# Optimization experiments

Measured on AMD Instinct MI355X. Metric: run time of the kernel, lower is better.

The kernel has to match this reference:

```python
"""One layer of a bidirectional hybrid encoder trunk (Hymba-style parallel head groups).

Layer (pre-RMSNorm, plain residual adds):
  x = x + 1/2 * SwiGLU_1(RMSNorm(x))                      macaron half-step FFN
  h = RMSNorm(x); P = h @ w_in                             single combined input projection
      P[:, :, :1536]  -> Hyena group   (v, x1, x2; 512 channels = 8 channel groups of 64)
      P[:, :, 1536:]  -> attention group (q, k, v; 8 heads x 64)
  y_hy = x2 * (H2 * (x1 * (H1 * v)))                       order-2 Hyena, bidirectional long convs
  y_at = mixture of dilated sliding-window attentions with ALiBi, merged by softmax denominators
  x = x + concat(RMSNorm(y_hy), RMSNorm(y_at)) @ w_out     single output projection
  x = x + 1/2 * SwiGLU_2(RMSNorm(x))                      macaron half-step FFN
  out = RMSNorm(x)
Input x: (BATCH, SEQ, D_MODEL) float32. Output: (BATCH, SEQ, D_MODEL).
"""
import math
import jax, jax.numpy as jnp
from jax import lax
import numpy as np

D_MODEL = 1024
BATCH = 8
SEQ = 2048
DEPTH = 1

D_MIX = D_MODEL
D_HYENA = D_MIX // 2
D_ATTN = D_MIX - D_HYENA
HEAD_DIM = 64
N_HEADS = D_ATTN // HEAD_DIM
HYENA_ORDER = 2
SHORT_CONV = 3
FILTER_EMB = 33
FILTER_BANDS = (FILTER_EMB - 1) // 2
FILTER_WIDTH = 64
N_DIRS = 2
DECAY_TARGET = 1e-2
FAST_DECAY_PCT = 0.3
SLOW_DECAY_PCT = 1.5
DILATED_PATTERNS = ((128, 1), (512, 4), (2048, 16))
D_FF = 2816
RMS_EPS = 1e-6
NEG_INF = -1e30


def rmsnorm(x, g):
    xf = x.astype(jnp.float32)
    y = xf * lax.rsqrt(jnp.mean(xf * xf, axis=-1, keepdims=True) + RMS_EPS)
    return (y * g.astype(jnp.float32)).astype(x.dtype)


def swiglu(h, w_gate, w_up, w_down):
    return (jax.nn.silu(h @ w_gate) * (h @ w_up)) @ w_down


def alibi_slopes():
    return jnp.asarray(np.array([2.0 ** (-8.0 * (i + 1) / N_HEADS) for i in range(N_HEADS)], np.float32))


def short_conv(u, w, b):
    L = u.shape[1]
    r = SHORT_CONV // 2
    up = jnp.pad(u, ((0, 0), (r, r), (0, 0)))
    y = b
    for i in range(SHORT_CONV):
        y = y + up[:, i:i + L] * w[i]
    return y


def hyena_filters(L, fw1, fb1, fw2, fb2, fw3, fb3, fw_out, f_freq):
    t = jnp.linspace(0.0, 1.0, L, dtype=jnp.float32)[:, None]
    w = 2.0 * math.pi * jnp.arange(L, dtype=jnp.float32)[:, None] / L
    f = jnp.linspace(1e-4, FILTER_BANDS - 1, FILTER_BANDS, dtype=jnp.float32)[None, :]
    z = jnp.concatenate([t, jnp.cos(f * w), -jnp.sin(f * w)], axis=-1)
    freq = f_freq.astype(jnp.float32)
    h = jnp.sin(freq * (z @ fw1.astype(jnp.float32) + fb1.astype(jnp.float32)))
    h = jnp.sin(freq * (h @ fw2.astype(jnp.float32) + fb2.astype(jnp.float32)))
    h = jnp.sin(freq * (h @ fw3.astype(jnp.float32) + fb3.astype(jnp.float32)))
    k = (h @ fw_out.astype(jnp.float32)).reshape(L, HYENA_ORDER, N_DIRS, D_HYENA)
    max_decay = math.log(DECAY_TARGET) / FAST_DECAY_PCT
    min_decay = math.log(DECAY_TARGET) / SLOW_DECAY_PCT
    deltas = jnp.linspace(min_decay, max_decay, D_HYENA, dtype=jnp.float32)
    decay = jnp.exp(-t * jnp.abs(deltas)[None, :])
    return k * decay[:, None, None, :]


def bidir_long_conv(u, h_fwd, h_bwd, skip):
    L = u.shape[1]
    h_full = jnp.concatenate([h_fwd, jnp.zeros_like(h_fwd[:1]), h_bwd[:0:-1]], axis=0)
    Hf = jnp.fft.rfft(h_full, axis=0)
    U = jnp.fft.rfft(u, n=2 * L, axis=1)
    y = jnp.fft.irfft(U * Hf[None], n=2 * L, axis=1)[:, :L]
    return y + u * skip


def hyena_mixer(u3, conv_w, conv_b, fw1, fb1, fw2, fb2, fw3, fb3, fw_out, f_freq, f_skip):
    L = u3.shape[1]
    u = short_conv(u3.astype(jnp.float32), conv_w.astype(jnp.float32), conv_b.astype(jnp.float32))
    v, x1, x2 = jnp.split(u, 3, axis=-1)
    filt = hyena_filters(L, fw1, fb1, fw2, fb2, fw3, fb3, fw_out, f_freq)
    skip = f_skip.astype(jnp.float32)
    z = v
    for o, gate in enumerate((x1, x2)):
        z = gate * bidir_long_conv(z, filt[:, o, 0], filt[:, o, 1], skip[o])
    return z


def dilated_window_attention(q, k, v, window, dilation, slopes):
    B, S, H, Dh = q.shape
    R = window // (2 * dilation)
    Lsub = S // dilation
    nblk = -(-Lsub // R)
    Lp = nblk * R

    def to_sub(a):
        return a.reshape(B, Lsub, dilation, H, Dh).transpose(0, 2, 3, 1, 4)

    qs, ks, vs = to_sub(q), to_sub(k), to_sub(v)
    qs = jnp.pad(qs, ((0, 0), (0, 0), (0, 0), (0, Lp - Lsub), (0, 0)))
    pad_kv = ((0, 0), (0, 0), (0, 0), (R, Lp - Lsub + R), (0, 0))
    ks, vs = jnp.pad(ks, pad_kv), jnp.pad(vs, pad_kv)
    qb = qs.reshape(B, dilation, H, nblk, R, Dh)

    def band(a):
        ab = a.reshape(B, dilation, H, nblk + 2, R, Dh)
        return jnp.concatenate([ab[:, :, :, :nblk], ab[:, :, :, 1:nblk + 1], ab[:, :, :, 2:]], axis=4)

    kb, vb = band(ks), band(vs)
    scores = jnp.einsum('bdhnqc,bdhnkc->bdhnqk', qb, kb) / math.sqrt(Dh)
    qi = jnp.arange(nblk)[:, None, None] * R + jnp.arange(R)[None, :, None]
    kj = jnp.arange(nblk)[:, None, None] * R + jnp.arange(3 * R)[None, None, :] - R
    rel = kj - qi
    valid = (jnp.abs(rel) <= R) & (kj >= 0) & (kj < Lsub)
    alibi = -slopes[:, None, None, None] * (dilation * jnp.abs(rel)).astype(jnp.float32)[None]
    scores = jnp.where(valid, scores + alibi[None, None], NEG_INF)
    m = jnp.max(scores, axis=-1, keepdims=True)
    p = jnp.exp(scores - m)
    den = jnp.sum(p, axis=-1, keepdims=True)
    out = jnp.einsum('bdhnqk,bdhnkc->bdhnqc', p, vb) / den
    lse = (m + jnp.log(den))[..., 0]
    out = out.reshape(B, dilation, H, Lp, Dh)[:, :, :, :Lsub].transpose(0, 3, 1, 2, 4).reshape(B, S, H, Dh)
    lse = lse.reshape(B, dilation, H, Lp)[..., :Lsub].transpose(0, 3, 1, 2).reshape(B, S, H)
    return out, lse


def dilated_attention_mixer(a3):
    B, S, _ = a3.shape
    a3 = a3.astype(jnp.float32)
    q, k, v = [t.reshape(B, S, N_HEADS, HEAD_DIM) for t in jnp.split(a3, 3, axis=-1)]
    slopes = alibi_slopes()
    outs, lses = [], []
    for window, dilation in DILATED_PATTERNS:
        o, l = dilated_window_attention(q, k, v, window, dilation, slopes)
        outs.append(o)
        lses.append(l)
    wts = jax.nn.softmax(jnp.stack(lses, axis=0), axis=0)
    out = jnp.sum(wts[..., None] * jnp.stack(outs, axis=0), axis=0)
    return out.reshape(B, S, D_ATTN)


def setup_inputs(seed: int = 0) -> dict:
    key = jax.random.key(seed)
    ks = jax.random.split(key, 32)
    f32 = jnp.float32
    nrm = lambda k, shape, s: jax.random.normal(k, shape, f32) * s
    gain = lambda k, n: 1.0 + 0.02 * jax.random.normal(k, (n,), f32)
    D, F = D_MODEL, D_FF
    return {
        "x": jax.random.normal(ks[0], (BATCH, SEQ, D), f32),
        "ffn1_norm_g": gain(ks[1], D),
        "ffn1_w_gate": nrm(ks[2], (D, F), D ** -0.5),
        "ffn1_w_up": nrm(ks[3], (D, F), D ** -0.5),
        "ffn1_w_down": nrm(ks[4], (F, D), F ** -0.5),
        "mix_norm_g": gain(ks[5], D),
        "w_in": nrm(ks[6], (D, 3 * D_HYENA + 3 * D_ATTN), D ** -0.5),
        "hy_conv_w": nrm(ks[7], (SHORT_CONV, 3 * D_HYENA), SHORT_CONV ** -0.5),
        "hy_conv_b": nrm(ks[8], (3 * D_HYENA,), 0.02),
        "hy_filt_w1": nrm(ks[9], (FILTER_EMB, FILTER_WIDTH), FILTER_EMB ** -0.5),
        "hy_filt_b1": nrm(ks[10], (FILTER_WIDTH,), 0.1),
        "hy_filt_w2": nrm(ks[11], (FILTER_WIDTH, FILTER_WIDTH), FILTER_WIDTH ** -0.5),
        "hy_filt_b2": nrm(ks[12], (FILTER_WIDTH,), 0.1),
        "hy_filt_w3": nrm(ks[13], (FILTER_WIDTH, FILTER_WIDTH), FILTER_WIDTH ** -0.5),
        "hy_filt_b3": nrm(ks[14], (FILTER_WIDTH,), 0.1),
        "hy_filt_w_out": nrm(ks[15], (FILTER_WIDTH, HYENA_ORDER * N_DIRS * D_HYENA), 0.1 * FILTER_WIDTH ** -0.5),
        "hy_filt_freq": 1.0 + 0.1 * jax.random.normal(ks[16], (FILTER_WIDTH,), f32),
        "hy_filt_skip": nrm(ks[17], (HYENA_ORDER, D_HYENA), 0.5),
        "hy_out_norm_g": gain(ks[18], D_HYENA),
        "attn_out_norm_g": gain(ks[19], D_ATTN),
        "w_out": nrm(ks[20], (D_MIX, D), D_MIX ** -0.5),
        "ffn2_norm_g": gain(ks[21], D),
        "ffn2_w_gate": nrm(ks[22], (D, F), D ** -0.5),
        "ffn2_w_up": nrm(ks[23], (D, F), D ** -0.5),
        "ffn2_w_down": nrm(ks[24], (F, D), F ** -0.5),
        "final_norm_g": gain(ks[25], D),
    }


def reference(x, ffn1_norm_g, ffn1_w_gate, ffn1_w_up, ffn1_w_down, mix_norm_g, w_in,
              hy_conv_w, hy_conv_b, hy_filt_w1, hy_filt_b1, hy_filt_w2, hy_filt_b2,
              hy_filt_w3, hy_filt_b3, hy_filt_w_out, hy_filt_freq, hy_filt_skip,
              hy_out_norm_g, attn_out_norm_g, w_out, ffn2_norm_g, ffn2_w_gate, ffn2_w_up,
              ffn2_w_down, final_norm_g):
    for _ in range(DEPTH):
        x = x + 0.5 * swiglu(rmsnorm(x, ffn1_norm_g), ffn1_w_gate, ffn1_w_up, ffn1_w_down)
        h = rmsnorm(x, mix_norm_g)
        proj = h @ w_in
        y_hy = hyena_mixer(proj[..., :3 * D_HYENA], hy_conv_w, hy_conv_b,
                           hy_filt_w1, hy_filt_b1, hy_filt_w2, hy_filt_b2,
                           hy_filt_w3, hy_filt_b3, hy_filt_w_out, hy_filt_freq, hy_filt_skip)
        y_at = dilated_attention_mixer(proj[..., 3 * D_HYENA:])
        y = jnp.concatenate([rmsnorm(y_hy, hy_out_norm_g), rmsnorm(y_at, attn_out_norm_g)], axis=-1)
        x = x + (y.astype(x.dtype) @ w_out)
        x = x + 0.5 * swiglu(rmsnorm(x, ffn2_norm_g), ffn2_w_gate, ffn2_w_up, ffn2_w_down)
    return rmsnorm(x, final_norm_g)
```

## Files before the change

kernel.hip:

```cpp
#include <hip/hip_runtime.h>
#include <hip/hip_cooperative_groups.h>
#include <cstdio>
#include <cstdint>
namespace cg = cooperative_groups;
namespace pg8 {
#define PG8_LAS __attribute__((address_space(3)))
typedef unsigned short bf16_t;
typedef short bf16x8 __attribute__((ext_vector_type(8)));
typedef float f32x4 __attribute__((ext_vector_type(4)));
typedef unsigned u32x4 __attribute__((ext_vector_type(4)));
constexpr int BM = 256, BK = 64, HALF = 128, HTB = HALF * BK * 2  , STAGE_BYTES = 8 * HTB, NXCD = 8, WGM = 8;

__host__ __device__ __forceinline__ int lds_byte(int r, int c) { const int st = (r >> 4) * 2 + (c >> 5), rr = r & 15, cc = c & 31, ob = rr * 64 + cc * 2; return st * 1024 + (ob ^ (((ob >> 9) & 1) << 5)); }
__host__ __device__ __forceinline__ void stage_rc(int b, int& R, int& C) { const int st = b / 1024, sb = b % 1024, swz = sb ^ (((sb >> 9) & 1) << 5); R = (st >> 1) * 16 + swz / 64; C = (st & 1) * 32 + (swz % 64) / 2; }
__host__ __device__ __forceinline__ int perm32(int rho) { const int n = rho >> 4, i = rho & 15; return 8 * (i >> 2) + 4 * n + (i & 3); }

struct Unit { int pm, pn, z; };
struct Gemm { const bf16_t* A; const bf16_t* Bt; int M, N, K; const bf16_t* A2; const bf16_t* Bt2; };

struct StaticOrder {
    int nM, nN, nwg, G, c;
    __host__ __device__ void init(int M, int N, int G_, int c_) { nM = M / BM; nN = N / BM; nwg = nM * nN; G = G_; c = c_; }
    __host__ __device__ bool next(int i, Unit& u) const {
        const long L = (long)i * G + c; if (L >= nwg) return false;
// ... 301 lines not shown
        { float a = b3;
#pragma unroll
          for (int i = 0; i < 64; ++i) a += hb[i] * w3l[i * 64 + j];
          H3[pos * 64 + j] = sinf(fq * a); }
        __syncthreads();
    }
}
__device__ __forceinline__ void filt_stage2(const Params& p, LAS unsigned char* lds, int tid) {
    LAS float* wl = (LAS float*)lds;
    const float* H3 = (const float*)(p.ws + WS_H3); bf16* G = (bf16*)(p.ws + WS_G);
    const int e = tid & 7, ps = tid >> 3;
    for (int cb = blockIdx.x; cb < 256; cb += gridDim.x) {
        const int col = 8 * cb + e, o = col >> 10, dir = (col >> 9) & 1, c = col & 511;
        __syncthreads();
        wl[(tid & 7) * 64 + (tid >> 3)] = p.in[I_FWO][(size_t)(tid >> 3) * 2048 + 8 * cb + (tid & 7)];
        __syncthreads();
        const float ad = 3.0701134573253943f + (float)c * ((15.350567286626972f - 3.0701134573253943f) / 511.0f);
        bf16* gp = G + (size_t)(c * 2 + o) * 4096;
        const LAS f32x4* wv = (const LAS f32x4*)(wl + e * 64);
#pragma unroll 1
        for (int k = 0; k < 32; ++k) {
            const int pos = 64 * k + ps; const f32x4* hr = (const f32x4*)(H3 + (size_t)pos * 64);
            float acc = 0.f;
#pragma unroll
            for (int q = 0; q < 16; ++q) { const f32x4 hv = hr[q], w4 = wv[q]; acc += (hv.x * w4.x + hv.y * w4.y) + (hv.z * w4.z + hv.w * w4.w); }
            const float val = acc * expf(-((float)pos / 2047.0f) * ad);
            if (dir == 0) gp[2048 + pos] = (bf16)f2bf(val); else if (pos > 0) gp[2048 - pos] = (bf16)f2bf(val); else gp[0] = 0;
        }
    }
    __syncthreads();
}

__device__ __forceinline__ float sconv(const bf16* row, int t, float w0, float w1, float w2, float bias) {
    float a = bias + w1 * bf2f(row[t]);
    if (t > 0) a += w0 * bf2f(row[t - 1]);
    if (t < SEQ - 1) a += w2 * bf2f(row[t + 1]);
    return a;
}
__device__ __forceinline__ void conv_unit_scalar(const Params& p, LAS unsigned char* lds, int c, int tid) {
    LAS float* g = (LAS float*)lds;
    LAS bf16* zA = (LAS bf16*)(lds + 16384);
    LAS bf16* zB = (LAS bf16*)(lds + 16384 + 32768);
    const bf16* PT = (const bf16*)(p.ws + WS_PT); const bf16* G = (const bf16*)(p.ws + WS_G); bf16* YHT = (bf16*)(p.ws + WS_YHT);
    const float* cw = p.in[I_CW]; const float* cb = p.in[I_CB];
    float x1c[4][8], x2c[4][8];
    {
        const float v0 = cw[c], v1 = cw[1536 + c], v2 = cw[3072 + c], vb = cb[c];
        const float a0 = cw[512 + c], a1 = cw[1536 + 512 + c], a2 = cw[3072 + 512 + c], ab = cb[512 + c];
        const float b0 = cw[1024 + c], b1 = cw[1536 + 1024 + c], b2 = cw[3072 + 1024 + c], bb = cb[1024 + c];
#pragma unroll
        for (int k = 0; k < 4; ++k)
#pragma unroll
            for (int b = 0; b < 8; ++b) { const int t = tid + 512 * k;
                zA[b * 2048 + t] = (bf16)f2bf(sconv(PT + (size_t)c * M + b * SEQ, t, v0, v1, v2, vb));
                x1c[k][b] = sconv(PT + (size_t)(512 + c) * M + b * SEQ, t, a0, a1, a2, ab);
                x2c[k][b] = sconv(PT + (size_t)(1024 + c) * M + b * SEQ, t, b0, b1, b2, bb); }
    }
    for (int o = 0; o < 2; ++o) {
        __syncthreads();
#pragma unroll
        for (int e = 0; e < 8; ++e) { const int idx = tid + 512 * e; g[idx] = bf2f(G[(size_t)(c * 2 + o) * 4096 + idx]); }
        __syncthreads();
        const LAS bf16* zin = o ? zB : zA;
        float acc[4][8];
#pragma unroll
        for (int k = 0; k < 4; ++k)
#pragma unroll
            for (int b = 0; b < 8; ++b) acc[k][b] = 0.f;
        for (int s = 0; s < SEQ; ++s) {
            float zv[8];
#pragma unroll
            for (int b = 0; b < 8; ++b) zv[b] = bf2f(zin[b * 2048 + s]);
#pragma unroll
            for (int k = 0; k < 4; ++k) { const float gv = g[2048 + tid + 512 * k - s];
#pragma unroll
                for (int b = 0; b < 8; ++b) acc[k][b] += gv * zv[b]; }
        }
        const float skip = p.in[I_SKIP][o * 512 + c];
#pragma unroll
        for (int k = 0; k < 4; ++k)
#pragma unroll
            for (int b = 0; b < 8; ++b) { const int t = tid + 512 * k; const float y = acc[k][b] + bf2f(zin[b * 2048 + t]) * skip;
                if (o == 0) zB[b * 2048 + t] = (bf16)f2bf(x1c[k][b] * y); else YHT[(size_t)c * M + b * SEQ + t] = (bf16)f2bf(x2c[k][b] * y); }
    }
    __syncthreads();
}
#define XB_TMO      128
#define XB_XCNT(j)  (256  + 64 * (j))
#define XB_XSUB(j)  (1280 + 64 * (j))
#define XB_XGEN(j)  (2304 + 64 * (j))
#define XB_TOP      3328
#define XB_TOPGEN   3392
#define XCD_BAR_WORDS 3456
#define XB_SPIN_CAP (1u << 18)

__device__ __forceinline__ unsigned xb_ld(unsigned* p)              { return __hip_atomic_load(p, __ATOMIC_RELAXED, __HIP_MEMORY_SCOPE_AGENT); }
__device__ __forceinline__ unsigned xb_add(unsigned* p, unsigned v) { return __hip_atomic_fetch_add(p, v, __ATOMIC_RELAXED, __HIP_MEMORY_SCOPE_AGENT); }
__device__ __forceinline__ unsigned xb_xcc_id() { return (unsigned)__builtin_amdgcn_s_getreg((3 << 11) | 20) & 0xFu; }
#define XB_SPIN(cond, bar) do { unsigned _sp = 0; while (cond) { __builtin_amdgcn_s_sleep(1); \
    if ((++_sp & 255u) == 0u) { if (xb_ld(&(bar)[XB_TMO])) break; if (_sp > XB_SPIN_CAP) { atomicAdd(&(bar)[XB_TMO], 1u); break; } } } } while (0)

struct XcdBarrier {
    unsigned* bar; unsigned x;
    volatile LAS unsigned* st;
};

__device__ __forceinline__ XcdBarrier xcd_barrier_post(unsigned* bar, volatile LAS unsigned* st) {
    XcdBarrier b; b.bar = bar; b.x = xb_xcc_id(); b.st = st;
    if (threadIdx.x == 0) (void)xb_add(&bar[XB_XCNT(b.x)], 1u);
    return b;
}
__device__ __forceinline__ void xcd_barrier_complete(unsigned* bar, unsigned x, unsigned& nloc, unsigned& nx) {
    const unsigned G = gridDim.x * gridDim.y * gridDim.z;
    unsigned sum, cnt, mine, sp = 0u;
    for (;;) {
        sum = 0u; cnt = 0u; mine = 0u;
#pragma unroll
        for (unsigned j = 0; j < 16; ++j) { const unsigned c = xb_ld(&bar[XB_XCNT(j)]); sum += c; cnt += (c > 0u) ? 1u : 0u; mine = (j == x) ? c : mine; }
        if (sum == G) break;
        __builtin_amdgcn_s_sleep(1);
        if ((++sp & 255u) == 0u) { if (xb_ld(&bar[XB_TMO])) break; if (sp > XB_SPIN_CAP) { atomicAdd(&bar[XB_TMO], 1u); break; } }
    }
    nloc = mine > 0u ? mine : 1u; nx = cnt > 0u ? cnt : 1u;
}

__device__ __forceinline__ void xcd_barrier(const XcdBarrier& b) {
    asm volatile("s_waitcnt vmcnt(0)" ::: "memory");
    __syncthreads();
    if (threadIdx.x == 0) {
        unsigned* bar = b.bar;
        __builtin_amdgcn_s_waitcnt(0);
        unsigned nloc = b.st[0], nx = b.st[1];
        if (nloc == 0u) { xcd_barrier_complete(bar, b.x, nloc, nx); b.st[0] = nloc; b.st[1] = nx; }
        const unsigned old = xb_add(&bar[XB_XSUB(b.x)], 1u);
        const unsigned gen = old / nloc;
        if (old + 1u == (gen + 1u) * nloc) {
            __builtin_amdgcn_fence(__ATOMIC_RELEASE, "agent");
            asm volatile("s_waitcnt vmcnt(0)" ::: "memory");
            const unsigned og = xb_add(&bar[XB_TOP], 1u);
            const unsigned tg = og / nx;
            if (og + 1u == (tg + 1u) * nx) xb_add(&bar[XB_TOPGEN], 1u);
            else XB_SPIN(xb_ld(&bar[XB_TOPGEN]) == tg, bar);
            __builtin_amdgcn_fence(__ATOMIC_ACQUIRE, "agent");
            xb_add(&bar[XB_XGEN(b.x)], 1u);
            asm volatile("s_waitcnt vmcnt(0)" ::: "memory");
        } else {
            XB_SPIN(xb_ld(&bar[XB_XGEN(b.x)]) == gen, bar);
            __builtin_amdgcn_fence(__ATOMIC_ACQUIRE, "agent");
            asm volatile("s_waitcnt vmcnt(0)" ::: "memory");
        }
    }
    __syncthreads();
}
constexpr int CV_GCS = 8224, CV_ZA = 8 * CV_GCS, CV_ZB = CV_ZA + 66 * 512, CV_R = CV_ZB + 66 * 512;
static_assert(CV_R + 8192 <= LDS_BYTES, "conv LDS map");
__device__ __forceinline__ void conv_build_gc(LAS unsigned char* lds, int tid) {
    const LAS bf16* R = (const LAS bf16*)(lds + CV_R);
#pragma unroll
    for (int s = 0; s < 8; ++s) {
        const int i0 = 4096 + s - 8 * tid; unsigned e[8];
#pragma unroll
        for (int jj = 0; jj < 8; ++jj) { const int idx = i0 - jj; e[jj] = (idx >= 1 && idx <= 4095) ? (unsigned)R[idx] : 0u; }
        u32x4 w; w.x = e[0] | (e[1] << 16); w.y = e[2] | (e[3] << 16); w.z = e[4] | (e[5] << 16); w.w = e[6] | (e[7] << 16);
        *(LAS u32x4*)(lds + s * CV_GCS + tid * 16) = w;
    }
}
__device__ __forceinline__ void conv_mma(LAS unsigned char* lds, int zoff, int wave, int lane, f32x4 (&acc)[4][2]) {
    const int fr = lane & 15, fq = lane >> 4;
    const LAS unsigned char* ab = lds + (fr & 7) * CV_GCS + (8 * fq - 8 * (fr >> 3) + 2048) * 2;
    const LAS unsigned char* zb = lds + zoff + (fr >> 3) * 512 + (fr & 7) * 64 + fq * 16 + 512;
#pragma unroll
    for (int jt = 0; jt < 4; ++jt) { acc[jt][0] = (f32x4){0.f, 0.f, 0.f, 0.f}; acc[jt][1] = (f32x4){0.f, 0.f, 0.f, 0.f}; }
    const int Dlo = 8 * wave - 63, Dhi = (8 * wave + 7) > 63 ? 63 : (8 * wave + 7);
#pragma unroll 2
    for (int D = Dlo; D <= Dhi; ++D) {
        const bf16x8 a0 = *(const LAS bf16x8*)(ab - 64 * D), a1 = *(const LAS bf16x8*)(ab - 64 * D - 32);
#pragma unroll
        for (int jt = 0; jt < 4; ++jt) { const int Q0 = 8 * wave + 2 * jt - D;
            if (Q0 >= -1 && Q0 <= 63) { const bf16x8 bv = *(const LAS bf16x8*)(zb + Q0 * 512);
                acc[jt][0] = __builtin_amdgcn_mfma_f32_16x16x32_bf16(a0, bv, acc[jt][0], 0, 0, 0);
                acc[jt][1] = __builtin_amdgcn_mfma_f32_16x16x32_bf16(a1, bv, acc[jt][1], 0, 0, 0); } }
    }
}
__device__ __forceinline__ f32x4 sconv4(const bf16* row, int t0, float w0, float w1, float w2, float bias) {
    const u32x2 v = *(const u32x2*)(row + t0);
    const float c0 = bf2f(v.x & 0xffffu), c1 = bf2f(v.x >> 16), c2 = bf2f(v.y & 0xffffu), c3 = bf2f(v.y >> 16);
    const float pm = (t0 & (SEQ - 1)) > 0 ? bf2f(row[t0 - 1]) : 0.f, pp = (t0 & (SEQ - 1)) + 4 < SEQ ? bf2f(row[t0 + 4]) : 0.f;
    f32x4 o; o.x = bias + w0 * pm + w1 * c0 + w2 * c1; o.y = bias + w0 * c0 + w1 * c1 + w2 * c2; o.z = bias + w0 * c1 + w1 * c2 + w2 * c3; o.w = bias + w0 * c2 + w1 * c3 + w2 * pp;
    return o;
}
__device__ __forceinline__ void conv_unit_mfma(const Params& p, LAS unsigned char* lds, int c, int tid) {
    const int lane = tid & 63, wave = __builtin_amdgcn_readfirstlane(tid >> 6), fr = lane & 15, fq = lane >> 4, nb = fr >> 3, b = fr & 7;
    const bf16* PT = (const bf16*)(p.ws + WS_PT); const bf16* G = (const bf16*)(p.ws + WS_G); bf16* YHT = (bf16*)(p.ws + WS_YHT);
    const float* cw = p.in[I_CW]; const float* cb = p.in[I_CB];
    __syncthreads();
    *(LAS u32x4*)(lds + CV_R + tid * 16) = *(const u32x4*)(G + (size_t)(c * 2) * 4096 + tid * 8);
    const u32x4 g1v = *(const u32x4*)(G + (size_t)(c * 2 + 1) * 4096 + tid * 8);
    if (tid < 128) { const int q = tid & 31, which = tid >> 5; unsigned zz; asm volatile("v_mov_b32 %0, 0" : "=v"(zz));
        *(LAS u32x4*)(lds + (which & 1 ? CV_ZB : CV_ZA) + (which & 2 ? 65 * 512 : 0) + q * 16) = (u32x4){zz, zz, zz, zz}; }
    f32x4 x1c[4][2], x2c[4][2];
    {
        const float v0 = cw[c], v1 = cw[1536 + c], v2 = cw[3072 + c], vb = cb[c];
        const float a0 = cw[512 + c], a1 = cw[1536 + 512 + c], a2 = cw[3072 + 512 + c], ab = cb[512 + c];
        const float b0 = cw[1024 + c], b1 = cw[1536 + 1024 + c], b2 = cw[3072 + 1024 + c], bb = cb[1024 + c];
#pragma unroll
        for (int jt = 0; jt < 4; ++jt)
#pragma unroll
            for (int h = 0; h < 2; ++h) { const int P = 8 * wave + 2 * jt + nb, t0 = 32 * P + 16 * h + 4 * fq;
                const f32x4 v = sconv4(PT + (size_t)c * M + b * SEQ, t0, v0, v1, v2, vb);
                u32x2 w; w.x = cvt_pk_bf16(v.x, v.y); w.y = cvt_pk_bf16(v.z, v.w);
                *(LAS u32x2*)(lds + CV_ZA + (P + 1) * 512 + b * 64 + (16 * h + 4 * fq) * 2) = w;
                x1c[jt][h] = sconv4(PT + (size_t)(512 + c) * M + b * SEQ, t0, a0, a1, a2, ab);
                x2c[jt][h] = sconv4(PT + (size_t)(1024 + c) * M + b * SEQ, t0, b0, b1, b2, bb); }
    }
    for (int o = 0; o < 2; ++o) {
        __syncthreads();
        if (o == 1) { *(LAS u32x4*)(lds + CV_R + tid * 16) = g1v; __syncthreads(); }
        conv_build_gc(lds, tid);
        __syncthreads();
        f32x4 acc[4][2];
        const int zoff = o ? CV_ZB : CV_ZA;
        conv_mma(lds, zoff, wave, lane, acc);
        const float skip = p.in[I_SKIP][o * 512 + c];
#pragma unroll
        for (int jt = 0; jt < 4; ++jt)
#pragma unroll
            for (int h = 0; h < 2; ++h) { const int P = 8 * wave + 2 * jt + nb, t0 = 32 * P + 16 * h + 4 * fq;
                const u32x2 zi = *(const LAS u32x2*)(lds + zoff + (P + 1) * 512 + b * 64 + (16 * h + 4 * fq) * 2);
                f32x4 y; y.x = acc[jt][h].x + bf2f(zi.x & 0xffffu) * skip; y.y = acc[jt][h].y + bf2f(zi.x >> 16) * skip; y.z = acc[jt][h].z + bf2f(zi.y & 0xffffu) * skip; y.w = acc[jt][h].w + bf2f(zi.y >> 16) * skip;
                const f32x4 gate = o ? x2c[jt][h] : x1c[jt][h]; y = y * gate;
                u32x2 w; w.x = cvt_pk_bf16(y.x, y.y); w.y = cvt_pk_bf16(y.z, y.w);
                if (o == 0) *(LAS u32x2*)(lds + CV_ZB + (P + 1) * 512 + b * 64 + (16 * h + 4 * fq) * 2) = w;
                else *(u32x2*)(YHT + (size_t)c * M + b * SEQ + t0) = w; }
    }
}
typedef short v4i16_t __attribute__((ext_vector_type(4)));
__device__ __forceinline__ s16x4 vtr(const LAS unsigned char* p) { return __builtin_bit_cast(s16x4, __builtin_amdgcn_ds_read_tr16_b64_v4i16((LAS v4i16_t*)p)); }
constexpr int ATT_VROW = 144;
constexpr int ATT_WAVE_LDS = 32 * ATT_VROW;
constexpr int ATT_NPAIR = 23;
__device__ __forceinline__ void att_pair_params(int pi, int tq0, int& st, int& kb) {
    if (pi < 5) { st = 16; kb = tq0 - 1024 + 512 * pi; }
    else if (pi < 11) { st = 4; kb = tq0 - 256 + 128 * (pi - 5); }
    else { st = 1; kb = tq0 - 64 + 32 * (pi - 11); }
}
__device__ __forceinline__ void att_load(const bf16* QKVb, int h, int st, int kb, int lane, bf16x8 (&kf)[2][2], u32x4 (&vv)[4]) {
    const int fr = lane & 15, fq = lane >> 4;
#pragma unroll
    for (int ab = 0; ab < 2; ++ab) { int tk = kb + st * (16 * ab + fr); tk = tk < 0 ? 0 : (tk > SEQ - 1 ? SEQ - 1 : tk);
        const bf16* kp = QKVb + (size_t)tk * NQKV + 512 + h * 64 + 8 * fq;
        kf[ab][0] = *(const bf16x8*)kp; kf[ab][1] = *(const bf16x8*)(kp + 32); }
#pragma unroll
    for (int e = 0; e < 4; ++e) { int tk = kb + st * (8 * e + (lane >> 3)); tk = tk < 0 ? 0 : (tk > SEQ - 1 ? SEQ - 1 : tk);
        vv[e] = *(const u32x4*)(QKVb + (size_t)tk * NQKV + 1024 + h * 64 + (lane & 7) * 8); }
}
__device__ __forceinline__ void attn_item(const Params& p, LAS unsigned char* vl, int item, int lane) {
    const int rcls = item & 15, stile = (item >> 4) & 7, h = (item >> 7) & 7, b = item >> 10;
    const int fr = lane & 15, fq = lane >> 4;
    const bf16* QKVb = (const bf16*)(p.ws + WS_QKV) + (size_t)b * SEQ * NQKV;
    const int tq0 = 256 * stile + rcls, tq = tq0 + 16 * fr;
    bf16x8 qf[2];
    { const bf16* qp = QKVb + (size_t)tq * NQKV + h * 64 + 8 * fq; qf[0] = *(const bf16x8*)qp; qf[1] = *(const bf16x8*)(qp + 32); }
    const float LOG2E = 1.4426950408889634f, NEG = -1e30f;
    const float slope2 = __builtin_amdgcn_exp2f(-(float)(h + 1)) * LOG2E, sc2 = 0.125f * LOG2E;
    float m = NEG, lpart = 0.f; f32x4 oacc[4];
#pragma unroll
    for (int mt = 0; mt < 4; ++mt) oacc[mt] = (f32x4){0.f, 0.f, 0.f, 0.f};
    bf16x8 kf[2][2], kfn[2][2]; u32x4 vv[4], vvn[4];
    int st, kb; att_pair_params(0, tq0, st, kb); att_load(QKVb, h, st, kb, lane, kf, vv);
    for (int pi = 0; pi < ATT_NPAIR; ++pi) {
        int stn = st, kbn = kb;
        if (pi + 1 < ATT_NPAIR) { att_pair_params(pi + 1, tq0, stn, kbn); att_load(QKVb, h, stn, kbn, lane, kfn, vvn); }
        f32x4 s[2];
#pragma unroll
        for (int ab = 0; ab < 2; ++ab) { s[ab] = (f32x4){0.f, 0.f, 0.f, 0.f};
            s[ab] = __builtin_amdgcn_mfma_f32_16x16x32_bf16(kf[ab][0], qf[0], s[ab], 0, 0, 0);
            s[ab] = __builtin_amdgcn_mfma_f32_16x16x32_bf16(kf[ab][1], qf[1], s[ab], 0, 0, 0); }
        float sv[8]; float mx = NEG;
#pragma unroll
        for (int ab = 0; ab < 2; ++ab)
#pragma unroll
            for (int r = 0; r < 4; ++r) { const int tk = kb + st * (16 * ab + 4 * fq + r); const int dl = tk - tq, adl = dl < 0 ? -dl : dl;
                const bool valid = ((unsigned)tk < (unsigned)SEQ) && (adl <= 64 * st);
                const float x = s[ab][r] * sc2 - slope2 * (float)adl; sv[ab * 4 + r] = valid ? x : NEG; mx = fmaxf(mx, sv[ab * 4 + r]); }
        mx = fmaxf(mx, __shfl_xor(mx, 16)); mx = fmaxf(mx, __shfl_xor(mx, 32));
        const float mnew = fmaxf(m, mx), alpha = __builtin_amdgcn_exp2f(m - mnew); m = mnew;
        float pv[8], ps = 0.f;
#pragma unroll
        for (int i = 0; i < 8; ++i) { pv[i] = sv[i] > -1e29f ? __builtin_amdgcn_exp2f(sv[i] - mnew) : 0.f; ps += pv[i]; }
        lpart = lpart * alpha + ps;
#pragma unroll
        for (int mt = 0; mt < 4; ++mt) oacc[mt] = oacc[mt] * alpha;
        u32x4 pw; pw.x = cvt_pk_bf16(pv[0], pv[1]); pw.y = cvt_pk_bf16(pv[2], pv[3]); pw.z = cvt_pk_bf16(pv[4], pv[5]); pw.w = cvt_pk_bf16(pv[6], pv[7]);
        const bf16x8 pb = __builtin_bit_cast(bf16x8, pw);
        asm volatile("" ::: "memory");
#pragma unroll
        for (int e = 0; e < 4; ++e) *(LAS u32x4*)(vl + (8 * e + (lane >> 3)) * ATT_VROW + (lane & 7) * 16) = vv[e];
        LDS_WAIT();
        const LAS unsigned char* va = vl + (4 * fq + (fr >> 2)) * ATT_VROW + (fr & 3) * 8;
#pragma unroll
        for (int mt = 0; mt < 4; ++mt) { const s16x4 lo = vtr(va + mt * 32), hi = vtr(va + 16 * ATT_VROW + mt * 32);
            const bf16x8 vf = (bf16x8){lo[0], lo[1], lo[2], lo[3], hi[0], hi[1], hi[2], hi[3]};
            oacc[mt] = __builtin_amdgcn_mfma_f32_16x16x32_bf16(vf, pb, oacc[mt], 0, 0, 0); }
        LDS_WAIT();
        st = stn; kb = kbn;
#pragma unroll
        for (int ab = 0; ab < 2; ++ab) { kf[ab][0] = kfn[ab][0]; kf[ab][1] = kfn[ab][1]; }
#pragma unroll
        for (int e = 0; e < 4; ++e) vv[e] = vvn[e];
    }
    float l = lpart; l += __shfl_xor(l, 16); l += __shfl_xor(l, 32);
    const float inv = 1.0f / l;
    bf16* yp = (bf16*)(p.ws + WS_YA) + (size_t)(b * SEQ + tq) * DH + h * 64 + 4 * fq;
#pragma unroll
    for (int mt = 0; mt < 4; ++mt) { u32x2 w; w.x = cvt_pk_bf16(oacc[mt][0] * inv, oacc[mt][1] * inv); w.y = cvt_pk_bf16(oacc[mt][2] * inv, oacc[mt][3] * inv); *(u32x2*)(yp + 16 * mt) = w; }
}

__device__ __forceinline__ void mixnorm_unit(const Params& p, LAS unsigned char* lds, int unit, int tid) {
    constexpr int RS = 136;
    const int m0 = unit * 64, lane = tid & 63, wave = tid >> 6;
    const bf16* YHT = (const bf16*)(p.ws + WS_YHT); const bf16* YA = (const bf16*)(p.ws + WS_YA); bf16* Y = (bf16*)(p.ws + WS_Y);
    __syncthreads();
    { const u32x4* src = (const u32x4*)(YHT + (size_t)tid * M + m0);
#pragma unroll
        for (int q = 0; q < 8; ++q) { const u32x4 v = src[q]; LAS unsigned* d = (LAS unsigned*)(lds + tid * RS + q * 16); d[0] = v.x; d[1] = v.y; d[2] = v.z; d[3] = v.w; } }
    __syncthreads();
    const float* ghy = p.in[I_GHY]; const float* gat = p.in[I_GAT];
    for (int k = 0; k < 8; ++k) {
        const int tok = 8 * wave + k, mrow = m0 + tok;
        float v[8]; float s = 0.f;
#pragma unroll
        for (int q = 0; q < 4; ++q) { const int c = 2 * lane + 128 * q;
            v[2 * q] = bf2f(*(const LAS bf16*)(lds + c * RS + tok * 2)); v[2 * q + 1] = bf2f(*(const LAS bf16*)(lds + (c + 1) * RS + tok * 2));
            s += v[2 * q] * v[2 * q] + v[2 * q + 1] * v[2 * q + 1]; }
        const float rstd = 1.0f / sqrtf(wave_sum(s) * (1.f / DH) + RMS_EPS);
#pragma unroll
        for (int q = 0; q < 4; ++q) { const int c = 2 * lane + 128 * q;
            *(unsigned*)(Y + (size_t)mrow * D + c) = cvt_pk_bf16(v[2 * q] * rstd * ghy[c], v[2 * q + 1] * rstd * ghy[c + 1]); }
        const u32x4 a = *(const u32x4*)(YA + (size_t)mrow * DH + 8 * lane);
        float w[8]; w[0] = bf2f(a.x & 0xffffu); w[1] = bf2f(a.x >> 16); w[2] = bf2f(a.y & 0xffffu); w[3] = bf2f(a.y >> 16); w[4] = bf2f(a.z & 0xffffu); w[5] = bf2f(a.z >> 16); w[6] = bf2f(a.w & 0xffffu); w[7] = bf2f(a.w >> 16);
        float s2 = 0.f;
#pragma unroll
        for (int e = 0; e < 8; ++e) s2 += w[e] * w[e];
        const float rstd2 = 1.0f / sqrtf(wave_sum(s2) * (1.f / DH) + RMS_EPS);
        const f32x4 g0 = *(const f32x4*)(gat + 8 * lane), g1 = *(const f32x4*)(gat + 8 * lane + 4);
        u32x4 o; o.x = cvt_pk_bf16(w[0] * rstd2 * g0.x, w[1] * rstd2 * g0.y); o.y = cvt_pk_bf16(w[2] * rstd2 * g0.z, w[3] * rstd2 * g0.w);
        o.z = cvt_pk_bf16(w[4] * rstd2 * g1.x, w[5] * rstd2 * g1.y); o.w = cvt_pk_bf16(w[6] * rstd2 * g1.z, w[7] * rstd2 * g1.w);
        *(u32x4*)(Y + (size_t)mrow * D + DH + 8 * lane) = o;
    }
}

__global__ void __launch_bounds__(NWAVES * 64, 2) fwd_kernel(Params p) {
    extern __shared__ __attribute__((aligned(16))) unsigned char lds_raw[];
    LAS unsigned char* lds = (LAS unsigned char*)lds_raw;
    cg::grid_group grid = cg::this_grid();
    const int tid = threadIdx.x, lane = tid & 63, wave = __builtin_amdgcn_readfirstlane(tid >> 6);
    const int G = gridDim.x, bx = blockIdx.x;
    const int gw = bx * NWAVES + wave, NGW = G * NWAVES;
    unsigned char* ws = p.ws;
    volatile LAS unsigned* MISC = (volatile LAS unsigned*)(lds + LDS_BYTES - 64);
    unsigned* barw = (unsigned*)(ws + WS_BAR);
    if (tid < 16) MISC[tid] = 0u;
    if (bx == 0) for (int i = tid; i < XCD_BAR_WORDS; i += NWAVES * 64) __hip_atomic_store(barw + i, 0u, __ATOMIC_RELAXED, __HIP_MEMORY_SCOPE_AGENT);
    __syncthreads();
    bf16* W1A = (bf16*)(ws + WS_W1A); bf16* W1D = (bf16*)(ws + WS_W1D); bf16* WIN = (bf16*)(ws + WS_WIN); bf16* WOUT = (bf16*)(ws + WS_WOUT);
    bf16* W2A = (bf16*)(ws + WS_W2A); bf16* W2D = (bf16*)(ws + WS_W2D); bf16* XN = (bf16*)(ws + WS_XN); bf16* HB = (bf16*)(ws + WS_H);
    bf16* PT = (bf16*)(ws + WS_PT); bf16* QKV = (bf16*)(ws + WS_QKV); bf16* Y = (bf16*)(ws + WS_Y);

    {
        LAS float* scr = (LAS float*)(lds + wave * 16384);
        constexpr int I_UP = 16 * 88, I_DN = 44 * 32, I_IN = 16 * 96, I_OUT = 16 * 32;
        constexpr int NITEMS = 2 * (2 * I_UP + I_DN) + I_IN + I_OUT;
        for (int it = gw; it < NITEMS; it += NGW) {
            int r = it;
            if (r < I_UP) { p0_transpose_mat(p.in[I_WG1], D, FF, W1A, 1, r, scr, lane); continue; } r -= I_UP;
            if (r < I_UP) { p0_transpose_mat(p.in[I_WU1], D, FF, W1A, 2, r, scr, lane); continue; } r -= I_UP;
            if (r < I_DN) { p0_transpose_mat(p.in[I_WD1], FF, D, W1D, 0, r, scr, lane); continue; } r -= I_DN;
            if (r < I_UP) { p0_transpose_mat(p.in[I_WG2], D, FF, W2A, 1, r, scr, lane); continue; } r -= I_UP;
            if (r < I_UP) { p0_transpose_mat(p.in[I_WU2], D, FF, W2A, 2, r, scr, lane); continue; } r -= I_UP;
            if (r < I_DN) { p0_transpose_mat(p.in[I_WD2], FF, D, W2D, 0, r, scr, lane); continue; } r -= I_DN;
            if (r < I_IN) { p0_transpose_mat(p.in[I_WIN], D, 3072, WIN, 0, r, scr, lane); continue; } r -= I_IN;
            p0_transpose_mat(p.in[I_WOUT], D, D, WOUT, 0, r, scr, lane);
        }
        for (int m = gw; m < M; m += NGW) rms_row_to_bf16(p.in[I_X] + (size_t)m * D, p.in[I_G1], XN + (size_t)m * D, lane);
        __syncthreads();
        filt_stage1(p, lds, tid);
    }
    grid.sync();
    const XcdBarrier bar = xcd_barrier_post(barw, MISC + 8);
    filt_stage2(p, lds, tid);
    {
        pg8::Gemm g{XN, W1A, M, 2 * FF, D, nullptr, nullptr}; pg8::StaticOrder S; S.init(M, 2 * FF, G, bx);
        pg8::EpiSwiglu E{HB, FF};
        pg8::gemm_phase<pg8::EpiSwiglu, pg8::StaticOrder, true, true>(lds, g, S, E);
    }
    xcd_barrier(bar);
    {
        pg8::Gemm g{HB, W1D, M, D, FF, nullptr, nullptr}; pg8::StaticOrder S; S.init(M, D, G, bx);
        pg8::EpiResid E{p.in[I_X], p.out, D, 0.5f};
        pg8::gemm_phase<pg8::EpiResid, pg8::StaticOrder, true, true>(lds, g, S, E);
    }
    xcd_barrier(bar);
    for (int m = gw; m < M; m += NGW) rms_row_to_bf16(p.out + (size_t)m * D, p.in[I_GMIX], XN + (size_t)m * D, lane);
    xcd_barrier(bar);
    {
        pg8::Gemm g{WIN, XN, 0, 0, D, XN, WIN + (size_t)NQKV * D}; pg8::WinOrder S; S.init(G, bx);
        pg8::EpiStore2 E{PT, M, QKV, NQKV};
        pg8::gemm_phase<pg8::EpiStore2, pg8::WinOrder, true, true>(lds, g, S, E);
    }
    xcd_barrier(bar);
    for (int c = bx; c < DH; c += G) conv_unit_mfma(p, lds, c, tid);
    __syncthreads();
    for (int it = gw; it < 8192; it += NGW) attn_item(p, lds + wave * ATT_WAVE_LDS, it, lane);
    xcd_barrier(bar);
    for (int u = bx; u < M / 64; u += G) mixnorm_unit(p, lds, u, tid);
    __syncthreads();
    xcd_barrier(bar);
    {
        pg8::Gemm g{Y, WOUT, M, D, D, nullptr, nullptr}; pg8::StaticOrder S; S.init(M, D, G, bx);
        pg8::EpiResid E{p.out, p.out, D, 1.0f};
        pg8::gemm_phase<pg8::EpiResid, pg8::StaticOrder, true, true>(lds, g, S, E);
    }
    xcd_barrier(bar);
    for (int m = gw; m < M; m += NGW) rms_row_to_bf16(p.out + (size_t)m * D, p.in[I_G2], XN + (size_t)m * D, lane);
    xcd_barrier(bar);
    {
        pg8::Gemm g{XN, W2A, M, 2 * FF, D, nullptr, nullptr}; pg8::StaticOrder S; S.init(M, 2 * FF, G, bx);
        pg8::EpiSwiglu E{HB, FF};
        pg8::gemm_phase<pg8::EpiSwiglu, pg8::StaticOrder, true, true>(lds, g, S, E);
    }
    xcd_barrier(bar);
    {
        pg8::Gemm g{HB, W2D, M, D, FF, nullptr, nullptr}; pg8::StaticOrder S; S.init(M, D, G, bx);
        pg8::EpiResid E{p.out, p.out, D, 0.5f};
        pg8::gemm_phase<pg8::EpiResid, pg8::StaticOrder, true, true>(lds, g, S, E);
    }
    xcd_barrier(bar);
    for (int m = gw; m < M; m += NGW) rms_row_to_f32(p.out + (size_t)m * D, p.in[I_GFIN], p.out + (size_t)m * D, lane);
}

extern "C" void kernel_launch(void* const* d_in, const int* in_sizes, int n_in, void* d_out, int out_size, void* d_ws, size_t ws_size, hipStream_t stream) {
    static int grid = 0;
    if (grid == 0) {
        if (n_in != 26 || in_sizes[0] != M * D || out_size != M * D || ws_size < WS_END) { fprintf(stderr, "kernel_launch: unexpected shapes (n_in %d, in0 %d, out %d, ws %zu)\n", n_in, n_in > 0 ? in_sizes[0] : -1, out_size, ws_size); grid = -1; return; }
        int dev = 0, cus = 0, per_cu = 0;
        hipGetDevice(&dev); hipDeviceGetAttribute(&cus, hipDeviceAttributeMultiprocessorCount, dev);
        if (hipFuncSetAttribute((const void*)fwd_kernel, hipFuncAttributeMaxDynamicSharedMemorySize, LDS_BYTES) != hipSuccess) { fprintf(stderr, "kernel_launch: hipFuncSetAttribute failed\n"); grid = -1; return; }
        if (hipOccupancyMaxActiveBlocksPerMultiprocessor(&per_cu, (const void*)fwd_kernel, NWAVES * 64, LDS_BYTES) != hipSuccess || per_cu < 1) { fprintf(stderr, "kernel_launch: occupancy query says %d blocks per CU\n", per_cu); (void)hipGetLastError(); grid = -1; return; }
        grid = cus;
    }
    if (grid < 0) return;
    Params prm{};
    for (int i = 0; i < 26; ++i) prm.in[i] = (const float*)d_in[i];
    prm.out = (float*)d_out; prm.ws = (unsigned char*)d_ws;
    void* args[] = {&prm};
    hipError_t e = hipLaunchCooperativeKernel((const void*)fwd_kernel, dim3(grid), dim3(NWAVES * 64), args, LDS_BYTES, stream);
    if (e != hipSuccess) fprintf(stderr, "kernel_launch: cooperative launch failed: %s (grid %d)\n", hipGetErrorString(e), grid);
}
```

Before: 1.182 ms.

## Software-pipeline Hyena conv MFMA loop and build Toeplitz tiles from registers

After: 1.120 ms. 1.06x faster.

```diff
diff --git a/kernel.hip b/kernel.hip
--- a/kernel.hip
+++ b/kernel.hip
@@ -477,40 +477,50 @@
     }
     __syncthreads();
 }
-constexpr int CV_GCS = 8224, CV_ZA = 8 * CV_GCS, CV_ZB = CV_ZA + 66 * 512, CV_R = CV_ZB + 66 * 512;
-static_assert(CV_R + 8192 <= LDS_BYTES, "conv LDS map");
-__device__ __forceinline__ void conv_build_gc(LAS unsigned char* lds, int tid) {
-    const LAS bf16* R = (const LAS bf16*)(lds + CV_R);
+constexpr int CV_GCS = 8224, CV_ZBLK = 79, CV_ZA = 8 * CV_GCS, CV_ZB = CV_ZA + CV_ZBLK * 512;
+static_assert(CV_ZB + CV_ZBLK * 512 <= LDS_BYTES - 64, "conv LDS map");
+__device__ __forceinline__ void conv_build_gc(LAS unsigned char* lds, int tid, const u32x4 lo, const u32x4 hi) {
+    const unsigned d[8] = {lo.x, lo.y, lo.z, lo.w, hi.x, hi.y, hi.z, hi.w};
 #pragma unroll
     for (int s = 0; s < 8; ++s) {
-        const int i0 = 4096 + s - 8 * tid; unsigned e[8];
-#pragma unroll
-        for (int jj = 0; jj < 8; ++jj) { const int idx = i0 - jj; e[jj] = (idx >= 1 && idx <= 4095) ? (unsigned)R[idx] : 0u; }
-        u32x4 w; w.x = e[0] | (e[1] << 16); w.y = e[2] | (e[3] << 16); w.z = e[4] | (e[5] << 16); w.w = e[6] | (e[7] << 16);
-        *(LAS u32x4*)(lds + s * CV_GCS + tid * 16) = w;
+        unsigned w[4];
+#pragma unroll
+        for (int j = 0; j < 4; ++j) { const int x = 8 + s - 2 * j, m = x >> 1;
+            if (x & 1) w[j] = __builtin_amdgcn_alignbit(d[m], d[m], 16);
+            else w[j] = (d[m] & 0xffffu) | (d[m - 1] & 0xffff0000u); }
+        *(LAS u32x4*)(lds + s * CV_GCS + tid * 16) = (u32x4){w[0], w[1], w[2], w[3]};
     }
 }
 __device__ __forceinline__ void conv_mma(LAS unsigned char* lds, int zoff, int wave, int lane, f32x4 (&acc)[4][2]) {
     const int fr = lane & 15, fq = lane >> 4;
-    const LAS unsigned char* ab = lds + (fr & 7) * CV_GCS + (8 * fq - 8 * (fr >> 3) + 2048) * 2;
-    const LAS unsigned char* zb = lds + zoff + (fr >> 3) * 512 + (fr & 7) * 64 + fq * 16 + 512;
+    const int Dlo = 8 * wave - 63, Dhi = 8 * wave + 7;
+    const LAS unsigned char* ap = lds + (fr & 7) * CV_GCS + (8 * fq - 8 * (fr >> 3) + 2048) * 2 - 64 * Dlo;
+    const LAS unsigned char* zp = lds + zoff + ((fr >> 3) + 7 + 8 * wave - Dlo) * 512 + (fr & 7) * 64 + fq * 16;
 #pragma unroll
     for (int jt = 0; jt < 4; ++jt) { acc[jt][0] = (f32x4){0.f, 0.f, 0.f, 0.f}; acc[jt][1] = (f32x4){0.f, 0.f, 0.f, 0.f}; }
-    const int Dlo = 8 * wave - 63, Dhi = (8 * wave + 7) > 63 ? 63 : (8 * wave + 7);
+    bf16x8 a0 = *(const LAS bf16x8*)ap, a1 = *(const LAS bf16x8*)(ap - 32), bv[4];
+#pragma unroll
+    for (int jt = 0; jt < 4; ++jt) bv[jt] = *(const LAS bf16x8*)(zp + 1024 * jt);
 #pragma unroll 2
-    for (int D = Dlo; D <= Dhi; ++D) {
-        const bf16x8 a0 = *(const LAS bf16x8*)(ab - 64 * D), a1 = *(const LAS bf16x8*)(ab - 64 * D - 32);
-#pragma unroll
-        for (int jt = 0; jt < 4; ++jt) { const int Q0 = 8 * wave + 2 * jt - D;
-            if (Q0 >= -1 && Q0 <= 63) { const bf16x8 bv = *(const LAS bf16x8*)(zb + Q0 * 512);
-                acc[jt][0] = __builtin_amdgcn_mfma_f32_16x16x32_bf16(a0, bv, acc[jt][0], 0, 0, 0);
-                acc[jt][1] = __builtin_amdgcn_mfma_f32_16x16x32_bf16(a1, bv, acc[jt][1], 0, 0, 0); } }
+    for (int i = 0; i <= Dhi - Dlo; ++i) {
+        const int in = i < Dhi - Dlo ? i + 1 : i;
+        const bf16x8 na0 = *(const LAS bf16x8*)(ap - 64 * in), na1 = *(const LAS bf16x8*)(ap - 64 * in - 32);
+        bf16x8 nb[4];
+#pragma unroll
+        for (int jt = 0; jt < 4; ++jt) nb[jt] = *(const LAS bf16x8*)(zp + 1024 * jt - 512 * in);
+#pragma unroll
+        for (int jt = 0; jt < 4; ++jt) {
+            acc[jt][0] = __builtin_amdgcn_mfma_f32_16x16x32_bf16(a0, bv[jt], acc[jt][0], 0, 0, 0);
+            acc[jt][1] = __builtin_amdgcn_mfma_f32_16x16x32_bf16(a1, bv[jt], acc[jt][1], 0, 0, 0); }
+        a0 = na0; a1 = na1;
+#pragma unroll
+        for (int jt = 0; jt < 4; ++jt) bv[jt] = nb[jt];
     }
 }
 __device__ __forceinline__ f32x4 sconv4(const bf16* row, int t0, float w0, float w1, float w2, float bias) {
     const u32x2 v = *(const u32x2*)(row + t0);
     const float c0 = bf2f(v.x & 0xffffu), c1 = bf2f(v.x >> 16), c2 = bf2f(v.y & 0xffffu), c3 = bf2f(v.y >> 16);
-    const float pm = (t0 & (SEQ - 1)) > 0 ? bf2f(row[t0 - 1]) : 0.f, pp = (t0 & (SEQ - 1)) + 4 < SEQ ? bf2f(row[t0 + 4]) : 0.f;
+    const float pm = t0 > 0 ? bf2f(row[t0 - 1]) : 0.f, pp = t0 + 4 < SEQ ? bf2f(row[t0 + 4]) : 0.f;
     f32x4 o; o.x = bias + w0 * pm + w1 * c0 + w2 * c1; o.y = bias + w0 * c0 + w1 * c1 + w2 * c2; o.z = bias + w0 * c1 + w1 * c2 + w2 * c3; o.w = bias + w0 * c2 + w1 * c3 + w2 * pp;
     return o;
 }
@@ -518,11 +528,15 @@
     const int lane = tid & 63, wave = __builtin_amdgcn_readfirstlane(tid >> 6), fr = lane & 15, fq = lane >> 4, nb = fr >> 3, b = fr & 7;
     const bf16* PT = (const bf16*)(p.ws + WS_PT); const bf16* G = (const bf16*)(p.ws + WS_G); bf16* YHT = (bf16*)(p.ws + WS_YHT);
     const float* cw = p.in[I_CW]; const float* cb = p.in[I_CB];
-    __syncthreads();
-    *(LAS u32x4*)(lds + CV_R + tid * 16) = *(const u32x4*)(G + (size_t)(c * 2) * 4096 + tid * 8);
-    const u32x4 g1v = *(const u32x4*)(G + (size_t)(c * 2 + 1) * 4096 + tid * 8);
-    if (tid < 128) { const int q = tid & 31, which = tid >> 5; unsigned zz; asm volatile("v_mov_b32 %0, 0" : "=v"(zz));
-        *(LAS u32x4*)(lds + (which & 1 ? CV_ZB : CV_ZA) + (which & 2 ? 65 * 512 : 0) + q * 16) = (u32x4){zz, zz, zz, zz}; }
+    u32x4 glo[2], ghi[2];
+#pragma unroll
+    for (int o = 0; o < 2; ++o) { const bf16* gp = G + (size_t)(c * 2 + o) * 4096 + 4088 - 8 * tid; glo[o] = *(const u32x4*)gp;
+        if (tid > 0) ghi[o] = *(const u32x4*)(gp + 8); else { unsigned zz; asm volatile("v_mov_b32 %0, 0" : "=v"(zz)); ghi[o] = (u32x4){zz, zz, zz, zz}; } }
+    __syncthreads();
+    { unsigned zz; asm volatile("v_mov_b32 %0, 0" : "=v"(zz));
+#pragma unroll
+        for (int k = 0; k < 2; ++k) { const int q = tid + 512 * k; if (q < 960) { const int z = q >= 480, r = q - 480 * z;
+            *(LAS u32x4*)(lds + (z ? CV_ZB : CV_ZA) + (r < 224 ? r * 16 : 71 * 512 + (r - 224) * 16)) = (u32x4){zz, zz, zz, zz}; } } }
     f32x4 x1c[4][2], x2c[4][2];
     {
         const float v0 = cw[c], v1 = cw[1536 + c], v2 = cw[3072 + c], vb = cb[c];
@@ -534,14 +548,14 @@
             for (int h = 0; h < 2; ++h) { const int P = 8 * wave + 2 * jt + nb, t0 = 32 * P + 16 * h + 4 * fq;
                 const f32x4 v = sconv4(PT + (size_t)c * M + b * SEQ, t0, v0, v1, v2, vb);
                 u32x2 w; w.x = cvt_pk_bf16(v.x, v.y); w.y = cvt_pk_bf16(v.z, v.w);
-                *(LAS u32x2*)(lds + CV_ZA + (P + 1) * 512 + b * 64 + (16 * h + 4 * fq) * 2) = w;
+                *(LAS u32x2*)(lds + CV_ZA + (P + 7) * 512 + b * 64 + (16 * h + 4 * fq) * 2) = w;
                 x1c[jt][h] = sconv4(PT + (size_t)(512 + c) * M + b * SEQ, t0, a0, a1, a2, ab);
                 x2c[jt][h] = sconv4(PT + (size_t)(1024 + c) * M + b * SEQ, t0, b0, b1, b2, bb); }
     }
+#pragma unroll
     for (int o = 0; o < 2; ++o) {
-        __syncthreads();
-        if (o == 1) { *(LAS u32x4*)(lds + CV_R + tid * 16) = g1v; __syncthreads(); }
-        conv_build_gc(lds, tid);
+        if (o == 1) __syncthreads();
+        conv_build_gc(lds, tid, glo[o], ghi[o]);
         __syncthreads();
         f32x4 acc[4][2];
         const int zoff = o ? CV_ZB : CV_ZA;
@@ -551,11 +565,11 @@
         for (int jt = 0; jt < 4; ++jt)
 #pragma unroll
             for (int h = 0; h < 2; ++h) { const int P = 8 * wave + 2 * jt + nb, t0 = 32 * P + 16 * h + 4 * fq;
-                const u32x2 zi = *(const LAS u32x2*)(lds + zoff + (P + 1) * 512 + b * 64 + (16 * h + 4 * fq) * 2);
+                const u32x2 zi = *(const LAS u32x2*)(lds + zoff + (P + 7) * 512 + b * 64 + (16 * h + 4 * fq) * 2);
                 f32x4 y; y.x = acc[jt][h].x + bf2f(zi.x & 0xffffu) * skip; y.y = acc[jt][h].y + bf2f(zi.x >> 16) * skip; y.z = acc[jt][h].z + bf2f(zi.y & 0xffffu) * skip; y.w = acc[jt][h].w + bf2f(zi.y >> 16) * skip;
                 const f32x4 gate = o ? x2c[jt][h] : x1c[jt][h]; y = y * gate;
                 u32x2 w; w.x = cvt_pk_bf16(y.x, y.y); w.y = cvt_pk_bf16(y.z, y.w);
-                if (o == 0) *(LAS u32x2*)(lds + CV_ZB + (P + 1) * 512 + b * 64 + (16 * h + 4 * fq) * 2) = w;
+                if (o == 0) *(LAS u32x2*)(lds + CV_ZB + (P + 7) * 512 + b * 64 + (16 * h + 4 * fq) * 2) = w;
                 else *(u32x2*)(YHT + (size_t)c * M + b * SEQ + t0) = w; }
     }
 }
@@ -675,25 +689,29 @@
     }
 }
 
+__device__ __forceinline__ int launder(int v) { asm volatile("" : "+v"(v)); return v; }
 __global__ void __launch_bounds__(NWAVES * 64, 2) fwd_kernel(Params p) {
     extern __shared__ __attribute__((aligned(16))) unsigned char lds_raw[];
     LAS unsigned char* lds = (LAS unsigned char*)lds_raw;
     cg::grid_group grid = cg::this_grid();
-    const int tid = threadIdx.x, lane = tid & 63, wave = __builtin_amdgcn_readfirstlane(tid >> 6);
+#define TID() launder((int)threadIdx.x)
+#define WAVE() __builtin_amdgcn_readfirstlane((int)(threadIdx.x >> 6))
+#define GW() (bx * NWAVES + WAVE())
     const int G = gridDim.x, bx = blockIdx.x;
-    const int gw = bx * NWAVES + wave, NGW = G * NWAVES;
+    const int NGW = G * NWAVES;
     unsigned char* ws = p.ws;
     volatile LAS unsigned* MISC = (volatile LAS unsigned*)(lds + LDS_BYTES - 64);
     unsigned* barw = (unsigned*)(ws + WS_BAR);
-    if (tid < 16) MISC[tid] = 0u;
-    if (bx == 0) for (int i = tid; i < XCD_BAR_WORDS; i += NWAVES * 64) __hip_atomic_store(barw + i, 0u, __ATOMIC_RELAXED, __HIP_MEMORY_SCOPE_AGENT);
+    if (threadIdx.x < 16) MISC[threadIdx.x] = 0u;
+    if (bx == 0) for (int i = threadIdx.x; i < XCD_BAR_WORDS; i += NWAVES * 64) __hip_atomic_store(barw + i, 0u, __ATOMIC_RELAXED, __HIP_MEMORY_SCOPE_AGENT);
     __syncthreads();
     bf16* W1A = (bf16*)(ws + WS_W1A); bf16* W1D = (bf16*)(ws + WS_W1D); bf16* WIN = (bf16*)(ws + WS_WIN); bf16* WOUT = (bf16*)(ws + WS_WOUT);
     bf16* W2A = (bf16*)(ws + WS_W2A); bf16* W2D = (bf16*)(ws + WS_W2D); bf16* XN = (bf16*)(ws + WS_XN); bf16* HB = (bf16*)(ws + WS_H);
     bf16* PT = (bf16*)(ws + WS_PT); bf16* QKV = (bf16*)(ws + WS_QKV); bf16* Y = (bf16*)(ws + WS_Y);
 
     {
-        LAS float* scr = (LAS float*)(lds + wave * 16384);
+        const int lane = TID() & 63, gw = GW();
+        LAS float* scr = (LAS float*)(lds + WAVE() * 16384);
         constexpr int I_UP = 16 * 88, I_DN = 44 * 32, I_IN = 16 * 96, I_OUT = 16 * 32;
         constexpr int NITEMS = 2 * (2 * I_UP + I_DN) + I_IN + I_OUT;
         for (int it = gw; it < NITEMS; it += NGW) {
@@ -707,13 +725,13 @@
             if (r < I_IN) { p0_transpose_mat(p.in[I_WIN], D, 3072, WIN, 0, r, scr, lane); continue; } r -= I_IN;
             p0_transpose_mat(p.in[I_WOUT], D, D, WOUT, 0, r, scr, lane);
         }
-        for (int m = gw; m < M; m += NGW) rms_row_to_bf16(p.in[I_X] + (size_t)m * D, p.in[I_G1], XN + (size_t)m * D, lane);
-        __syncthreads();
-        filt_stage1(p, lds, tid);
+        { const int ln = TID() & 63; for (int m = gw; m < M; m += NGW) rms_row_to_bf16(p.in[I_X] + (size_t)m * D, p.in[I_G1], XN + (size_t)m * D, ln); }
+        __syncthreads();
+        filt_stage1(p, lds, TID());
     }
     grid.sync();
     const XcdBarrier bar = xcd_barrier_post(barw, MISC + 8);
-    filt_stage2(p, lds, tid);
+    filt_stage2(p, lds, TID());
     {
         pg8::Gemm g{XN, W1A, M, 2 * FF, D, nullptr, nullptr}; pg8::StaticOrder S; S.init(M, 2 * FF, G, bx);
         pg8::EpiSwiglu E{HB, FF};
@@ -726,7 +744,7 @@
         pg8::gemm_phase<pg8::EpiResid, pg8::StaticOrder, true, true>(lds, g, S, E);
     }
     xcd_barrier(bar);
-    for (int m = gw; m < M; m += NGW) rms_row_to_bf16(p.out + (size_t)m * D, p.in[I_GMIX], XN + (size_t)m * D, lane);
+    { const int ln = TID() & 63, gw = GW(); for (int m = gw; m < M; m += NGW) rms_row_to_bf16(p.out + (size_t)m * D, p.in[I_GMIX], XN + (size_t)m * D, ln); }
     xcd_barrier(bar);
     {
         pg8::Gemm g{WIN, XN, 0, 0, D, XN, WIN + (size_t)NQKV * D}; pg8::WinOrder S; S.init(G, bx);
@@ -734,11 +752,11 @@
         pg8::gemm_phase<pg8::EpiStore2, pg8::WinOrder, true, true>(lds, g, S, E);
     }
     xcd_barrier(bar);
-    for (int c = bx; c < DH; c += G) conv_unit_mfma(p, lds, c, tid);
-    __syncthreads();
-    for (int it = gw; it < 8192; it += NGW) attn_item(p, lds + wave * ATT_WAVE_LDS, it, lane);
-    xcd_barrier(bar);
-    for (int u = bx; u < M / 64; u += G) mixnorm_unit(p, lds, u, tid);
+    { const int td = TID(); for (int c = bx; c < DH; c += G) conv_unit_mfma(p, lds, c, td); }
+    __syncthreads();
+    { const int ln = TID() & 63, gw = GW(); for (int it = gw; it < 8192; it += NGW) attn_item(p, lds + WAVE() * ATT_WAVE_LDS, it, ln); }
+    xcd_barrier(bar);
+    { const int td = TID(); for (int u = bx; u < M / 64; u += G) mixnorm_unit(p, lds, u, td); }
     __syncthreads();
     xcd_barrier(bar);
     {
@@ -747,7 +765,7 @@
         pg8::gemm_phase<pg8::EpiResid, pg8::StaticOrder, true, true>(lds, g, S, E);
     }
     xcd_barrier(bar);
-    for (int m = gw; m < M; m += NGW) rms_row_to_bf16(p.out + (size_t)m * D, p.in[I_G2], XN + (size_t)m * D, lane);
+    { const int ln = TID() & 63, gw = GW(); for (int m = gw; m < M; m += NGW) rms_row_to_bf16(p.out + (size_t)m * D, p.in[I_G2], XN + (size_t)m * D, ln); }
     xcd_barrier(bar);
     {
         pg8::Gemm g{XN, W2A, M, 2 * FF, D, nullptr, nullptr}; pg8::StaticOrder S; S.init(M, 2 * FF, G, bx);
@@ -761,7 +779,7 @@
         pg8::gemm_phase<pg8::EpiResid, pg8::StaticOrder, true, true>(lds, g, S, E);
     }
     xcd_barrier(bar);
-    for (int m = gw; m < M; m += NGW) rms_row_to_f32(p.out + (size_t)m * D, p.in[I_GFIN], p.out + (size_t)m * D, lane);
+    { const int ln = TID() & 63, gw = GW(); for (int m = gw; m < M; m += NGW) rms_row_to_f32(p.out + (size_t)m * D, p.in[I_GFIN], p.out + (size_t)m * D, ln); }
 }
 
 extern "C" void kernel_launch(void* const* d_in, const int* in_sizes, int n_in, void* d_out, int out_size, void* d_ws, size_t ws_size, hipStream_t stream) {
```
